# Kernel tuning notes

Measured on AMD Instinct MI355X. Metric: run time of the kernel, lower is better.

The kernel has to match this reference:

```python
"""Hybrid interleaved decoder trunk: 4 pre-norm residual layers.

Even layers use an HGRN2 gated linear recurrence (state expansion, learned
per-layer forget lower bound); odd layers use gated linear attention (GLA,
low-rank data-dependent key-dim decay). Both are evaluated in chunkwise form.
In every layer the token mixer shares one combined input projection with a
4-head cross-attention into 256 memory tokens; the two head-group outputs are
concatenated and mapped back by one output projection. Every layer is followed
by a SwiGLU FFN, and the trunk ends with a final RMSNorm.

Inputs:  x (BATCH, SEQ, D_MODEL), mem (BATCH, 256, D_MODEL), plus weights.
Output:  (BATCH, SEQ, D_MODEL).
"""
import jax, jax.numpy as jnp
from jax import lax

D_MODEL = 2048
BATCH = 2
SEQ = 8192
DEPTH = 4

N_MEM = 256
NUM_MIXERS = 2
N_A = (DEPTH + 1) // 2
N_B = DEPTH // 2
MIX_WIDTH = (3 * D_MODEL) // 4
XA_HEADS = 4
XA_WIDTH = D_MODEL - MIX_WIDTH
XA_DIM = XA_WIDTH // XA_HEADS
HGRN_HEAD_DIM = 128
HGRN_HEADS = MIX_WIDTH // HGRN_HEAD_DIM
GLA_HEADS = 4
GLA_KEY_WIDTH = MIX_WIDTH // 2
GLA_DK = GLA_KEY_WIDTH // GLA_HEADS
GLA_DV = MIX_WIDTH // GLA_HEADS
GLA_GATE_RANK = 16
GLA_GATE_NORMALIZER = 16.0
CHUNK = 64
D_FF = ((8 * D_MODEL // 3 + 255) // 256) * 256
EPS = 1e-6
HGRN_IN = 4 * MIX_WIDTH + XA_WIDTH
GLA_IN = 2 * GLA_KEY_WIDTH + 2 * MIX_WIDTH + GLA_GATE_RANK + XA_WIDTH


def _rmsnorm(x, gain):
    xf = x.astype(jnp.float32)
    y = xf * lax.rsqrt(jnp.mean(xf * xf, axis=-1, keepdims=True) + EPS)
    return (y * gain.astype(jnp.float32)).astype(x.dtype)


def _split_heads(t, n_heads):
    return t.reshape(t.shape[:-1] + (n_heads, t.shape[-1] // n_heads))


def _chunk_gated_linear_attention(q, k, v, log_a):
    """S_t = diag(exp(log_a_t)) S_{t-1} + k_t v_t^T ; o_t = S_t^T q_t, causal.
    q, k, log_a: (B, T, H, dk) float32; v: (B, T, H, dv) float32 -> (B, T, H, dv).
    """
    b, t, h, dk = q.shape
    dv = v.shape[-1]
    n = t // CHUNK

    def to_chunks(u):
        return u.reshape(b, n, CHUNK, h, u.shape[-1]).transpose(1, 0, 3, 2, 4)

    mask = jnp.tril(jnp.ones((CHUNK, CHUNK), dtype=bool))

    def step(state, inp):
        qc, kc, vc, gc = inp
        cum = jnp.cumsum(gc, axis=2)
        inter = jnp.einsum('bhtd,bhde->bhte', qc * jnp.exp(cum), state)
        diff = cum[:, :, :, None, :] - cum[:, :, None, :, :]
        decay = jnp.exp(jnp.where(mask[:, :, None], diff, -jnp.inf))
        scores = jnp.einsum('bhtd,bhsd,bhtsd->bhts', qc, kc, decay)
        intra = jnp.einsum('bhts,bhse->bhte', scores, vc)
        last = cum[:, :, -1, :]
        new_state = jnp.exp(last)[..., None] * state + jnp.einsum(
            'bhsd,bhse->bhde', kc * jnp.exp(last[:, :, None, :] - cum), vc)
        return new_state, inter + intra

    s0 = jnp.zeros((b, h, dk, dv), jnp.float32)
    _, out = lax.scan(step, s0, (to_chunks(q), to_chunks(k), to_chunks(v), to_chunks(log_a)))
    return out.transpose(1, 0, 3, 2, 4).reshape(b, t, h, dv)


def _gated_head_norm(o, gain, gate_raw, n_heads):
    """Per-head RMSNorm of the mixer readout times a SiLU output gate."""
    of = o * lax.rsqrt(jnp.mean(o * o, axis=-1, keepdims=True) + EPS) * gain.astype(jnp.float32)
    gate = jax.nn.silu(_split_heads(gate_raw.astype(jnp.float32), n_heads))
    y = of * gate
    return y.reshape(y.shape[:2] + (n_heads * y.shape[-1],))


def _hgrn2_mixer(hn, w_in, lb, onorm):
    """HGRN2: f = lb + (1-lb) sigmoid(W_f x); S_t = diag(f) S + (1-f) i^T; o = S^T q."""
    f32 = jnp.float32
    proj = hn @ w_in
    q, f, i, g, xq = jnp.split(proj, [MIX_WIDTH, 2 * MIX_WIDTH, 3 * MIX_WIDTH, 4 * MIX_WIDTH], axis=-1)
    f = lb + (1.0 - lb) * jax.nn.sigmoid(f.astype(f32))
    log_f = jnp.log(f)
    k = 1.0 - f
    q = jax.nn.silu(q.astype(f32))
    o = _chunk_gated_linear_attention(
        _split_heads(q, HGRN_HEADS), _split_heads(k, HGRN_HEADS),
        _split_heads(i.astype(f32), HGRN_HEADS), _split_heads(log_f, HGRN_HEADS))
    y = _gated_head_norm(o, onorm, g, HGRN_HEADS)
    return y.astype(hn.dtype), xq


def _gla_mixer(hn, w_in, w_gk, b_gk, onorm):
    """GLA: low-rank key-dim decay alpha = exp(logsigmoid(x W1 W2 + b) / 16)."""
    f32 = jnp.float32
    proj = hn @ w_in
    kw, w, r = GLA_KEY_WIDTH, MIX_WIDTH, GLA_GATE_RANK
    q, k, v, g, gk_low, xq = jnp.split(
        proj, [kw, 2 * kw, 2 * kw + w, 2 * kw + 2 * w, 2 * kw + 2 * w + r], axis=-1)
    log_a = jax.nn.log_sigmoid((gk_low @ w_gk + b_gk).astype(f32)) / GLA_GATE_NORMALIZER
    q = q.astype(f32) * (GLA_DK ** -0.5)
    o = _chunk_gated_linear_attention(
        _split_heads(q, GLA_HEADS), _split_heads(k.astype(f32), GLA_HEADS),
        _split_heads(v.astype(f32), GLA_HEADS), _split_heads(log_a, GLA_HEADS))
    y = _gated_head_norm(o, onorm, g, GLA_HEADS)
    return y.astype(hn.dtype), xq


def _memory_attention(xq, mem_n, w_kv):
    """4-head cross-attention from every position into the fixed memory tokens."""
    f32 = jnp.float32
    k, v = jnp.split(mem_n @ w_kv, 2, axis=-1)
    q = _split_heads(xq, XA_HEADS).astype(f32)
    k = _split_heads(k, XA_HEADS).astype(f32)
    v = _split_heads(v, XA_HEADS).astype(f32)
    s = jnp.einsum('bthd,bmhd->bhtm', q, k) * (XA_DIM ** -0.5)
    p = jax.nn.softmax(s, axis=-1)
    o = jnp.einsum('bhtm,bmhd->bthd', p, v)
    return o.reshape(o.shape[:2] + (XA_WIDTH,)).astype(xq.dtype)


def setup_inputs(seed: int = 0) -> dict:
    key = jax.random.key(seed)
    ks = jax.random.split(key, 20)
    f32 = jnp.float32

    def nrm(k, shape, scale):
        return jax.random.normal(k, shape, f32) * scale

    def gain(k, shape):
        return 1.0 + 0.02 * jax.random.normal(k, shape, f32)

    return {
        "x": jax.random.normal(ks[0], (BATCH, SEQ, D_MODEL), f32),
        "mem": jax.random.normal(ks[1], (BATCH, N_MEM, D_MODEL), f32),
        "norm_mix": gain(ks[2], (DEPTH, D_MODEL)),
        "norm_ffn": gain(ks[3], (DEPTH, D_MODEL)),
        "norm_mem": gain(ks[4], (D_MODEL,)),
        "norm_final": gain(ks[5], (D_MODEL,)),
        "hgrn_w_in": nrm(ks[6], (N_A, D_MODEL, HGRN_IN), D_MODEL ** -0.5),
        "hgrn_lb_logits": nrm(ks[7], (N_A, MIX_WIDTH), 0.5),
        "hgrn_onorm": gain(ks[8], (N_A, HGRN_HEAD_DIM)),
        "gla_w_in": nrm(ks[9], (N_B, D_MODEL, GLA_IN), D_MODEL ** -0.5),
        "gla_w_gk": nrm(ks[10], (N_B, GLA_GATE_RANK, GLA_KEY_WIDTH), GLA_GATE_RANK ** -0.5),
        "gla_b_gk": nrm(ks[11], (N_B, GLA_KEY_WIDTH), 0.01),
        "gla_onorm": gain(ks[12], (N_B, GLA_DV)),
        "w_mem_kv": nrm(ks[13], (DEPTH, D_MODEL, 2 * XA_WIDTH), D_MODEL ** -0.5),
        "w_out": nrm(ks[14], (DEPTH, D_MODEL, D_MODEL), D_MODEL ** -0.5),
        "w_gate_up": nrm(ks[15], (DEPTH, D_MODEL, 2 * D_FF), D_MODEL ** -0.5),
        "w_down": nrm(ks[16], (DEPTH, D_FF, D_MODEL), D_FF ** -0.5),
    }


def reference(x, mem, norm_mix, norm_ffn, norm_mem, norm_final,
              hgrn_w_in, hgrn_lb_logits, hgrn_onorm,
              gla_w_in, gla_w_gk, gla_b_gk, gla_onorm,
              w_mem_kv, w_out, w_gate_up, w_down):
    mem_n = _rmsnorm(mem, norm_mem)
    cs = jnp.cumsum(jax.nn.softmax(hgrn_lb_logits.astype(jnp.float32), axis=0), axis=0)
    lbs = cs - cs[0:1]

    h = x
    for layer in range(DEPTH):
        hn = _rmsnorm(h, norm_mix[layer])
        j = layer // NUM_MIXERS
        if layer % NUM_MIXERS == 0:
            y, xq = _hgrn2_mixer(hn, hgrn_w_in[j], lbs[j], hgrn_onorm[j])
        else:
            y, xq = _gla_mixer(hn, gla_w_in[j], gla_w_gk[j], gla_b_gk[j], gla_onorm[j])
        xa = _memory_attention(xq, mem_n, w_mem_kv[layer])
        h = h + jnp.concatenate([y, xa], axis=-1) @ w_out[layer]

        hn = _rmsnorm(h, norm_ffn[layer])
        gate, up = jnp.split(hn @ w_gate_up[layer], 2, axis=-1)
        h = h + (jax.nn.silu(gate) * up) @ w_down[layer]
    return _rmsnorm(h, norm_final)
```

## Files before the change

kernel.hip:

```cpp
#include <hip/hip_runtime.h>
#ifndef WGM_G4
#define WGM_G4 4
#endif
#ifndef WGM_G2
#define WGM_G2 4
#endif
#include <hip/hip_cooperative_groups.h>
#include <cstdio>
#include <cstdint>
namespace cg = cooperative_groups;
namespace pg8 {
#define PG8_LAS __attribute__((address_space(3)))
typedef unsigned short bf16_t;
typedef short bf16x8 __attribute__((ext_vector_type(8)));
typedef float f32x4 __attribute__((ext_vector_type(4)));
typedef unsigned u32x4 __attribute__((ext_vector_type(4)));
typedef unsigned u32x2 __attribute__((ext_vector_type(2)));
constexpr int BM = 256, BK = 64, HALF = 128, HTB = HALF * BK * 2  , STAGE_BYTES = 8 * HTB, NXCD = 8, WGM = 8;

__host__ __device__ __forceinline__ int lds_byte(int r, int c) { const int st = (r >> 4) * 2 + (c >> 5), rr = r & 15, cc = c & 31, ob = rr * 64 + cc * 2; return st * 1024 + (ob ^ (((ob >> 9) & 1) << 5)); }
__host__ __device__ __forceinline__ void stage_rc(int b, int& R, int& C) { const int st = b / 1024, sb = b % 1024, swz = sb ^ (((sb >> 9) & 1) << 5); R = (st >> 1) * 16 + swz / 64; C = (st & 1) * 32 + (swz % 64) / 2; }
__host__ __device__ __forceinline__ int perm32(int rho) { const int n = rho >> 4, i = rho & 15; return 8 * (i >> 2) + 4 * n + (i & 3); }

struct Unit { int pm, pn; };
// ... 5 lines not shown
    __host__ __device__ bool next(int i, Unit& u) const {
        const long L = (long)i * G + c; if (L >= nwg) return false;
        int wgid = (int)L; { const int q = nwg / NXCD, r = nwg % NXCD, xcd = wgid % NXCD, off = wgid / NXCD; wgid = (xcd < r ? xcd * (q + 1) : r * (q + 1) + (xcd - r) * q) + off; }
        const int nig = wgm * nN, gid = wgid / nig, fm = gid * wgm, gsz = (nM - fm) < wgm ? (nM - fm) : wgm;
        u.pm = fm + ((wgid % nig) % gsz); u.pn = (wgid % nig) / gsz; return true;
    }
    __device__ __forceinline__ void a_ready(const Unit&) const {}
    __device__ __forceinline__ void done(const Unit&) const {}
};
__device__ __forceinline__ unsigned cvt_pk_bf16(float lo, float hi) { unsigned r; asm volatile("v_cvt_pk_bf16_f32 %0, %1, %2" : "=v"(r) : "v"(lo), "v"(hi)); return r; }
constexpr float RMS_EPS = 1e-6f;
__device__ __forceinline__ float row_rstd(const float* ssqp, int row, int fq) {
    const float* pr = ssqp + (size_t)row * 32 + 8 * fq; const f32x4 a = *(const f32x4*)pr, b = *(const f32x4*)(pr + 4);
    float s = ((a[0] + a[1]) + (a[2] + a[3])) + ((b[0] + b[1]) + (b[2] + b[3]));
    s += __shfl_xor(s, 16); s += __shfl_xor(s, 32);
    return rsqrtf(s * (1.0f / 2048.0f) + RMS_EPS);
}
__device__ __forceinline__ float fsilu(float g) { return g * __builtin_amdgcn_rcpf(1.0f + __builtin_amdgcn_exp2f(-1.44269504f * g)); }
template <bool SCALE> struct EpiScaleBf16 {
    static constexpr bool PERM = true, AFTER_DRAIN = false;
    bf16_t* O; int ldc; const float* ssq;
    __device__ __forceinline__ void operator()(const f32x4 (&acc)[2][2][4][2], const Unit& u, int wr, int wc, int fr, int fq) const {
        const int row0 = u.pm * BM + wr * 64 + fr, col0 = u.pn * BM + wc * 32 + 8 * fq;
#pragma unroll
        for (int ai = 0; ai < 2; ++ai)
#pragma unroll
            for (int m = 0; m < 4; ++m) {
                const int row = row0 + ai * HALF + m * 16;
                float r = 1.0f; if (SCALE) r = row_rstd(ssq, row, fq);
                bf16_t* rowp = O + (size_t)row * ldc + col0;
#pragma unroll
                for (int bj = 0; bj < 2; ++bj) { const f32x4 v0 = acc[ai][bj][m][0] * r, v1 = acc[ai][bj][m][1] * r;
                    u32x4 w; w.x = cvt_pk_bf16(v0[0], v0[1]); w.y = cvt_pk_bf16(v0[2], v0[3]); w.z = cvt_pk_bf16(v1[0], v1[1]); w.w = cvt_pk_bf16(v1[2], v1[3]);
                    *(u32x4*)(rowp + bj * HALF) = w; }
            }
    }
};
struct EpiSwiglu {
    static constexpr bool PERM = true, AFTER_DRAIN = false;
    bf16_t* O; int ldo; const float* ssq;
    __device__ __forceinline__ void operator()(const f32x4 (&acc)[2][2][4][2], const Unit& u, int wr, int wc, int fr, int fq) const {
        const int row0 = u.pm * BM + wr * 64 + fr, col0 = u.pn * HALF + wc * 32 + 8 * fq;
#pragma unroll
        for (int ai = 0; ai < 2; ++ai)
#pragma unroll
            for (int m = 0; m < 4; ++m) {
                const int row = row0 + ai * HALF + m * 16;
                const float r = row_rstd(ssq, row, fq);
                float y[8];
#pragma unroll
                for (int n = 0; n < 2; ++n)
#pragma unroll
                    for (int j = 0; j < 4; ++j) { const float g = acc[ai][0][m][n][j] * r, up = acc[ai][1][m][n][j] * r; y[n * 4 + j] = fsilu(g) * up; }
                u32x4 w; w.x = cvt_pk_bf16(y[0], y[1]); w.y = cvt_pk_bf16(y[2], y[3]); w.z = cvt_pk_bf16(y[4], y[5]); w.w = cvt_pk_bf16(y[6], y[7]);
                *(u32x4*)(O + (size_t)row * ldo + col0) = w;
            }
    }
};
struct EpiResid {
    static constexpr bool PERM = false, AFTER_DRAIN = false;
    const float* Hin; float* Hout; bf16_t* HB; float* ssq;
    __device__ __forceinline__ void operator()(const f32x4 (&acc)[2][2][4][2], const Unit& u, int wr, int wc, int fr, int fq) const {
        const int row0 = u.pm * BM + wr * 64 + fr, col0 = u.pn * BM + wc * 32 + 4 * fq;
#pragma unroll
        for (int ai = 0; ai < 2; ++ai)
#pragma unroll
            for (int m = 0; m < 4; ++m) {
                const int row = row0 + ai * HALF + m * 16; const size_t off = (size_t)row * 2048 + col0; float ss = 0.f;
#pragma unroll
                for (int bj = 0; bj < 2; ++bj)
#pragma unroll
                    for (int n = 0; n < 2; ++n) { const size_t o = off + bj * HALF + n * 16;
                        const f32x4 h = *(const f32x4*)(Hin + o) + acc[ai][bj][m][n];
                        *(f32x4*)(Hout + o) = h;
                        u32x2 w; w.x = cvt_pk_bf16(h[0], h[1]); w.y = cvt_pk_bf16(h[2], h[3]); *(u32x2*)(HB + o) = w;
                        ss += (h[0] * h[0] + h[1] * h[1]) + (h[2] * h[2] + h[3] * h[3]); }
                ss += __shfl_xor(ss, 16); ss += __shfl_xor(ss, 32);
                if (fq == 0) ssq[(size_t)row * 32 + u.pn * 4 + wc] = ss;
                if ((m & 3) == 3) asm volatile("" ::: "memory");
            }
    }
};
struct EpiResidBf {
    static constexpr bool PERM = false, AFTER_DRAIN = false;
    bf16_t* HB; float* ssq;
    __device__ __forceinline__ void operator()(const f32x4 (&acc)[2][2][4][2], const Unit& u, int wr, int wc, int fr, int fq) const {
        const int row0 = u.pm * BM + wr * 64 + fr, col0 = u.pn * BM + wc * 32 + 4 * fq;
#pragma unroll
        for (int ai = 0; ai < 2; ++ai)
#pragma unroll
            for (int m = 0; m < 4; ++m) {
                const int row = row0 + ai * HALF + m * 16; const size_t off = (size_t)row * 2048 + col0; float ss = 0.f;
#pragma unroll
                for (int bj = 0; bj < 2; ++bj)
#pragma unroll
                    for (int n = 0; n < 2; ++n) { const size_t o = off + bj * HALF + n * 16;
                        const u32x2 hw = *(const u32x2*)(HB + o);
                        const float h0 = __uint_as_float(hw.x << 16) + acc[ai][bj][m][n][0], h1 = __uint_as_float(hw.x & 0xffff0000u) + acc[ai][bj][m][n][1];
                        const float h2 = __uint_as_float(hw.y << 16) + acc[ai][bj][m][n][2], h3 = __uint_as_float(hw.y & 0xffff0000u) + acc[ai][bj][m][n][3];
                        u32x2 w; w.x = cvt_pk_bf16(h0, h1); w.y = cvt_pk_bf16(h2, h3); *(u32x2*)(HB + o) = w;
                        const float r0 = __uint_as_float(w.x << 16), r1 = __uint_as_float(w.x & 0xffff0000u), r2 = __uint_as_float(w.y << 16), r3 = __uint_as_float(w.y & 0xffff0000u);
                        ss += (r0 * r0 + r1 * r1) + (r2 * r2 + r3 * r3); }
                ss += __shfl_xor(ss, 16); ss += __shfl_xor(ss, 32);
                if (fq == 0) ssq[(size_t)row * 32 + u.pn * 4 + wc] = ss;
            }
    }
};
template <class Epi, class Sched, bool ALIGN_EPI = false, bool SP2 = false>
__device__ __forceinline__ void gemm_phase(PG8_LAS unsigned char* lds, const Gemm g, const Sched& S, const Epi& E) {
    int tid_raw = threadIdx.x; asm volatile("" : "+v"(tid_raw));
    const int tid = tid_raw, wid = __builtin_amdgcn_readfirstlane(tid >> 6), lane = tid & 63, wr = wid >> 2, wc = wid & 3, fr = lane & 15, fq = lane >> 4;
    const int K = g.K, nt = K / BK;
    unsigned voffA[2], voffB[2];
#pragma unroll
    for (int i = 0; i < 2; ++i) { int R, C; stage_rc(tid * 16 + i * 8192, R, C); const int Rb = Epi::PERM ? ((R & ~31) + perm32(R & 31)) : R;
        voffA[i] = (unsigned)(R * K + C) * 2u; voffB[i] = (unsigned)(Rb * K + C) * 2u; }
    const size_t kstep = (size_t)(BK * 2);
    const size_t hstep = (size_t)HALF * K * 2;
    const size_t tstep = 2 * hstep;
    const unsigned ldsw = (unsigned)wid * 1024u;
    const int aoff = lds_byte(wr * 64 + fr, fq * 8), boff = lds_byte(wc * 32 + fr, fq * 8);
#define PG8_SA(b, h) (((b) * 2 + (h)) * HTB)
#define PG8_SB(b, h) ((4 + (b) * 2 + (h)) * HTB)
#define PG8_STAGE(bufoff, gbase, voff) do { _Pragma("unroll") for (int _i = 0; _i < 2; ++_i) \
        __builtin_amdgcn_global_load_lds((const unsigned*)((const char*)(gbase) + (voff)[_i]), (PG8_LAS unsigned*)(lds + (bufoff) + ldsw + _i * 8192), 16, 0, 0); } while (0)
#define PG8_LDA(dst, b, h) do { _Pragma("unroll") for (int m = 0; m < 4; ++m) _Pragma("unroll") for (int k = 0; k < 2; ++k) dst[m][k] = *(const PG8_LAS bf16x8*)(lds + PG8_SA(b, h) + aoff + m * 2048 + k * 1024); } while (0)
#define PG8_LDB(dst, b, h) do { _Pragma("unroll") for (int n = 0; n < 2; ++n) _Pragma("unroll") for (int k = 0; k < 2; ++k) dst[n][k] = *(const PG8_LAS bf16x8*)(lds + PG8_SB(b, h) + boff + n * 2048 + k * 1024); } while (0)
#define PG8_MMA(ai, bj, At, Bt) do { __builtin_amdgcn_s_setprio(1); _Pragma("unroll") for (int m = 0; m < 4; ++m) _Pragma("unroll") for (int n = 0; n < 2; ++n) _Pragma("unroll") for (int k = 0; k < 2; ++k) \
        acc[ai][bj][m][n] = __builtin_amdgcn_mfma_f32_16x16x32_bf16(Bt[n][k], At[m][k], acc[ai][bj][m][n], 0, 0, 0); __builtin_amdgcn_s_setprio(0); } while (0)
#define PG8_WAIT_V(n) asm volatile("s_waitcnt vmcnt(" #n ")" ::: "memory")
#define PG8_WAIT_L(n) asm volatile("s_waitcnt lgkmcnt(" #n ")" ::: "memory")
#define PG8_BAR __builtin_amdgcn_s_barrier()
#define PG8_SCHED __builtin_amdgcn_sched_barrier(0)
    Unit cur, nxt; int ui = 0;
    if (!S.next(0, cur)) return;
    f32x4 acc[2][2][4][2];
#pragma unroll
    for (int a = 0; a < 2; ++a)
#pragma unroll
        for (int b = 0; b < 2; ++b)
#pragma unroll
            for (int m = 0; m < 4; ++m)
#pragma unroll
                for (int n = 0; n < 2; ++n) acc[a][b][m][n] = (f32x4){0.f, 0.f, 0.f, 0.f};
    bf16x8 At[4][2], B0[2][2], B1[2][2];
    const char* cA = (const char*)g.A + (size_t)cur.pm * tstep; const char* cB = (const char*)g.Bt + (size_t)cur.pn * tstep;
    S.a_ready(cur);
    if constexpr (SP2) {
        PG8_STAGE(PG8_SB(0, 0), cB, voffB); PG8_STAGE(PG8_SB(0, 1), cB + hstep, voffB); PG8_STAGE(PG8_SA(0, 0), cA, voffA); PG8_STAGE(PG8_SA(0, 1), cA + hstep, voffA);
        if (wr == 1) PG8_BAR;
        PG8_WAIT_V(2); PG8_BAR;
        PG8_STAGE(PG8_SB(1, 0), cB + kstep, voffB); PG8_STAGE(PG8_SA(1, 0), cA + kstep, voffA); PG8_STAGE(PG8_SB(1, 1), cB + hstep + kstep, voffB);
        PG8_WAIT_V(6); PG8_BAR;
    } else {
        PG8_STAGE(PG8_SB(0, 0), cB, voffB); PG8_STAGE(PG8_SA(0, 0), cA, voffA); PG8_STAGE(PG8_SB(0, 1), cB + hstep, voffB); PG8_STAGE(PG8_SA(0, 1), cA + hstep, voffA);
        if (wr == 1) PG8_BAR;
        PG8_WAIT_V(4); PG8_BAR;
        PG8_STAGE(PG8_SB(1, 0), cB + kstep, voffB); PG8_STAGE(PG8_SA(1, 0), cA + kstep, voffA); PG8_STAGE(PG8_SB(1, 1), cB + hstep + kstep, voffB);
        PG8_WAIT_V(6); PG8_BAR;
    }
    for (;;) {
        const bool has_next = S.next(ui + 1, nxt);
        const char* nA = has_next ? (const char*)g.A + (size_t)nxt.pm * tstep : cA; const char* nB = has_next ? (const char*)g.Bt + (size_t)nxt.pn * tstep : cB;
        for (int t = 0; t < nt; t += 2) {
            const bool last = (t == nt - 2);
            const char* a1 = cA + (size_t)(t + 1) * kstep;
            const char* a2 = last ? nA : cA + (size_t)(t + 2) * kstep; const char* b2 = last ? nB : cB + (size_t)(t + 2) * kstep;
            const char* a3 = a2 + kstep; const char* b3 = b2 + kstep;
            if (last && has_next) S.a_ready(nxt);
            if constexpr (SP2) {
            PG8_LDB(B0, 0, 0); PG8_LDB(B1, 0, 1); PG8_SCHED; PG8_LDA(At, 0, 0); PG8_STAGE(PG8_SA(1, 1), a1 + hstep, voffA);
            PG8_WAIT_V(8); PG8_WAIT_L(0); PG8_BAR; PG8_MMA(0, 0, At, B0); PG8_MMA(0, 1, At, B1); PG8_BAR; PG8_SCHED;
            PG8_LDA(At, 0, 1); PG8_STAGE(PG8_SB(0, 0), b2, voffB); PG8_STAGE(PG8_SB(0, 1), b2 + hstep, voffB); PG8_STAGE(PG8_SA(0, 0), a2, voffA);
            PG8_WAIT_V(8); PG8_WAIT_L(0); PG8_BAR; PG8_MMA(1, 0, At, B0); PG8_MMA(1, 1, At, B1); PG8_BAR; PG8_SCHED;
            PG8_LDB(B0, 1, 0); PG8_LDB(B1, 1, 1); PG8_SCHED; PG8_LDA(At, 1, 0); PG8_STAGE(PG8_SA(0, 1), a2 + hstep, voffA);
            PG8_WAIT_V(8); PG8_WAIT_L(0); PG8_BAR; PG8_MMA(0, 0, At, B0); PG8_MMA(0, 1, At, B1); PG8_BAR; PG8_SCHED;
            PG8_LDA(At, 1, 1); PG8_STAGE(PG8_SB(1, 0), b3, voffB); PG8_STAGE(PG8_SB(1, 1), b3 + hstep, voffB); PG8_STAGE(PG8_SA(1, 0), a3, voffA);
            PG8_WAIT_V(8); PG8_WAIT_L(0); PG8_BAR; PG8_MMA(1, 0, At, B0); PG8_MMA(1, 1, At, B1); PG8_BAR; PG8_SCHED;
            } else {
            PG8_LDB(B0, 0, 0); PG8_SCHED; PG8_LDA(At, 0, 0); PG8_STAGE(PG8_SA(1, 1), a1 + hstep, voffA);
            PG8_WAIT_L(8); PG8_BAR; PG8_WAIT_L(0); PG8_MMA(0, 0, At, B0); PG8_BAR; PG8_SCHED;
            PG8_LDB(B1, 0, 1); PG8_STAGE(PG8_SB(0, 0), b2, voffB);
            PG8_BAR; PG8_WAIT_L(0); PG8_MMA(0, 1, At, B1); PG8_BAR;
            PG8_LDA(At, 0, 1); PG8_STAGE(PG8_SA(0, 0), a2, voffA);
            PG8_BAR; PG8_WAIT_L(0); PG8_MMA(1, 0, At, B0); PG8_BAR; PG8_SCHED;
// ... 440 lines not shown
#pragma unroll
        for (int tb = 0; tb < 4; ++tb) bq[tb] = *(const LAS bf16x8*)(lds + QI_OFF + (16 * tb + fr) * RS + ks * 64 + g * 16);
#pragma unroll
        for (int x = 0; x < NS; ++x) {
            const int ea = 16 * (wave * NS + x) + fr, sl = ea >> 7, ei = ea & 127;
            bf16x8 afr; if (HG) afr = sfr[x][ks]; else afr = *(const bf16x8*)(p.us + (((size_t)c * 12 + h * NS + sl) * 128 + ei) * DK + ks * 32 + g * 8);
#pragma unroll
            for (int tb = 0; tb < 4; ++tb) acc[x][tb] = __builtin_amdgcn_mfma_f32_16x16x32_bf16(afr, bq[tb], acc[x][tb], 0, 0, 0);
        }
    }
#pragma unroll
    for (int ks = 0; ks < 2; ++ks) {
        bf16x8 bp[4];
#pragma unroll
        for (int tb = 0; tb < 4; ++tb) bp[tb] = *(const LAS bf16x8*)(lds + P_OFF + (16 * tb + fr) * TS + ks * 64 + g * 16);
#pragma unroll
        for (int x = 0; x < NS; ++x) {
            const int ea = 16 * (wave * NS + x) + fr, sl = ea >> 7, ei = ea & 127;
            bf16x8 afr; if (HG) afr = vfr[x][ks]; else afr = *(const bf16x8*)(p.vtg + (((size_t)c * 12 + h * NS + sl) * 128 + ei) * 64 + ks * 32 + g * 8);
#pragma unroll
            for (int tb = 0; tb < 4; ++tb) acc[x][tb] = __builtin_amdgcn_mfma_f32_16x16x32_bf16(afr, bp[tb], acc[x][tb], 0, 0, 0);
        }
    }
    LAS float* red = (LAS float*)(lds + RED_OFF);
#pragma unroll
    for (int tb = 0; tb < 4; ++tb) { float ss = 0.f;
#pragma unroll
        for (int x = 0; x < NS; ++x) ss += (acc[x][tb][0] * acc[x][tb][0] + acc[x][tb][1] * acc[x][tb][1]) + (acc[x][tb][2] * acc[x][tb][2] + acc[x][tb][3] * acc[x][tb][3]);
        ss += __shfl_xor(ss, 16); ss += __shfl_xor(ss, 32);
        if (g == 0) red[wave * 64 + 16 * tb + fr] = ss; }
    __syncthreads();
#pragma unroll
    for (int tb = 0; tb < 4; ++tb) { float tsum = 0.f;
#pragma unroll
        for (int w = 0; w < 8; ++w) tsum += red[w * 64 + 16 * tb + fr];
        const float rstd = rsqrtf(tsum * (1.0f / DV) + EPS); const int row = row0 + 16 * tb + fr;
#pragma unroll
        for (int x = 0; x < NS; ++x) { const int e0 = 16 * (wave * NS + x) + 4 * g;
            const u32x2 gw2 = gpre[x][tb]; const f32x4 gn = *(const f32x4*)(p.onorm + e0);
            const float g0 = bflo(gw2.x), g1 = bfhi(gw2.x), g2 = bflo(gw2.y), g3 = bfhi(gw2.y);
            const float y0 = acc[x][tb][0] * rstd * gn.x * pg8::fsilu(g0), y1 = acc[x][tb][1] * rstd * gn.y * pg8::fsilu(g1), y2 = acc[x][tb][2] * rstd * gn.z * pg8::fsilu(g2), y3 = acc[x][tb][3] * rstd * gn.w * pg8::fsilu(g3);
            u32x2 w; w.x = pk2(y0, y1); w.y = pk2(y2, y3); *(u32x2*)(p.cat + (size_t)row * D + h * DV + e0) = w; }
    }
}
template <bool HG> __device__ __forceinline__ void xa_item(const bf16* proj, const bf16* memk, const bf16* memvt, bf16* cat, int l, int wi, int lane) {
    typedef MC<HG> C; constexpr int LD = C::LD;
    const int tblk = wi >> 2, hd = wi & 3, fr = lane & 15, g = lane >> 4, b = tblk >> 9;
    bf16x8 qf[4];
#pragma unroll
    for (int ks = 0; ks < 4; ++ks) qf[ks] = *(const bf16x8*)(proj + (size_t)(16 * tblk + fr) * LD + C::XQOFF + hd * 128 + ks * 32 + g * 8);
    f32x4 st[16];
    const bf16* kb = memk + (size_t)(b * 256 + fr) * 2048 + l * 512 + hd * 128 + g * 8;
#pragma unroll
    for (int mb = 0; mb < 16; ++mb) { f32x4 a = (f32x4){0.f, 0.f, 0.f, 0.f};
#pragma unroll
        for (int ks = 0; ks < 4; ++ks) { const bf16x8 kf = *(const bf16x8*)(kb + (size_t)(16 * mb) * 2048 + ks * 32); a = __builtin_amdgcn_mfma_f32_16x16x32_bf16(kf, qf[ks], a, 0, 0, 0); }
        st[mb] = a; }
    float mx = -3.0e38f;
#pragma unroll
    for (int mb = 0; mb < 16; ++mb) mx = fmaxf(fmaxf(fmaxf(st[mb][0], st[mb][1]), fmaxf(st[mb][2], st[mb][3])), mx);
    mx = fmaxf(mx, __shfl_xor(mx, 16)); mx = fmaxf(mx, __shfl_xor(mx, 32));
    constexpr float SC = 0.08838834764831845f * 1.44269504f; float sum = 0.f;
#pragma unroll
    for (int mb = 0; mb < 16; ++mb)
#pragma unroll
        for (int r = 0; r < 4; ++r) { const float pz = __builtin_amdgcn_exp2f((st[mb][r] - mx) * SC); st[mb][r] = pz; sum += pz; }
    sum += __shfl_xor(sum, 16); sum += __shfl_xor(sum, 32);
    const float inv = __builtin_amdgcn_rcpf(sum);
    bf16x8 pf[8];
#pragma unroll
    for (int kk = 0; kk < 8; ++kk) { u32x4 w; w.x = pk2(st[2 * kk][0], st[2 * kk][1]); w.y = pk2(st[2 * kk][2], st[2 * kk][3]); w.z = pk2(st[2 * kk + 1][0], st[2 * kk + 1][1]); w.w = pk2(st[2 * kk + 1][2], st[2 * kk + 1][3]);
        pf[kk] = __builtin_bit_cast(bf16x8, w); }
    const bf16* vb = memvt + (size_t)(l * 512 + hd * 128 + fr) * 512 + b * 256 + 4 * g;
#pragma unroll
    for (int eb = 0; eb < 8; ++eb) { f32x4 o = (f32x4){0.f, 0.f, 0.f, 0.f};
#pragma unroll
        for (int kk = 0; kk < 8; ++kk) { const u32x2 v0 = *(const u32x2*)(vb + (size_t)(16 * eb) * 512 + 32 * kk), v1 = *(const u32x2*)(vb + (size_t)(16 * eb) * 512 + 32 * kk + 16);
            u32x4 w; w.x = v0.x; w.y = v0.y; w.z = v1.x; w.w = v1.y;
            o = __builtin_amdgcn_mfma_f32_16x16x32_bf16(__builtin_bit_cast(bf16x8, w), pf[kk], o, 0, 0, 0); }
        u32x2 w; w.x = pk2(o[0] * inv, o[1] * inv); w.y = pk2(o[2] * inv, o[3] * inv);
        *(u32x2*)(cat + (size_t)(16 * tblk + fr) * D + MIXW + hd * 128 + 16 * eb + 4 * g) = w; }
}

template <bool HG, class F> __device__ __forceinline__ void xa_phase(const bf16* proj, const bf16* memk, const bf16* memvt, bf16* cat, int l, LAS unsigned char* lds, int tid, int lane, int wave, int w0, const F& other) {
    typedef MC<HG> C; constexpr int LD = C::LD, KS = 272, VS = 528, K_OFF = 0, V_OFF = 256 * KS;
    static_assert(V_OFF + 128 * VS <= 140 * 1024, "XA LDS");
    const int bx = blockIdx.x, bh = bx & 7, b = bh >> 2, hd = bh & 3, part = bx >> 3;
#pragma unroll
    for (int i = 0; i < 8; ++i) { const int ci = tid + NTHR * i, m = ci >> 4, cj = ci & 15;
        *(LAS u32x4*)(lds + K_OFF + m * KS + cj * 16) = *(const u32x4*)(memk + (size_t)(b * 256 + m) * 2048 + l * 512 + hd * 128 + cj * 8); }
#pragma unroll
    for (int i = 0; i < 8; ++i) { const int ci = tid + NTHR * i, e = ci >> 5, cj = ci & 31;
        *(LAS u32x4*)(lds + V_OFF + e * VS + cj * 16) = *(const u32x4*)(memvt + (size_t)(l * 512 + hd * 128 + e) * 512 + b * 256 + cj * 8); }
    __syncthreads();
    const int fr = lane & 15, g = lane >> 4;
    if (wave < w0) other();
    else
    for (int j = wave - w0; j < 16; j += NWAVES - w0) {
        const int tblk = b * 512 + part * 16 + j;
        bf16x8 qf[4];
#pragma unroll
        for (int ks = 0; ks < 4; ++ks) qf[ks] = *(const bf16x8*)(proj + (size_t)(16 * tblk + fr) * LD + C::XQOFF + hd * 128 + ks * 32 + g * 8);
        f32x4 st[16];
#pragma unroll
        for (int mb = 0; mb < 16; ++mb) { f32x4 a = (f32x4){0.f, 0.f, 0.f, 0.f};
#pragma unroll
            for (int ks = 0; ks < 4; ++ks) { const bf16x8 kf = *(const LAS bf16x8*)(lds + K_OFF + (16 * mb + fr) * KS + ks * 64 + g * 16); a = __builtin_amdgcn_mfma_f32_16x16x32_bf16(kf, qf[ks], a, 0, 0, 0); }
            st[mb] = a; }
        float mx = -3.0e38f;
#pragma unroll
        for (int mb = 0; mb < 16; ++mb) mx = fmaxf(fmaxf(fmaxf(st[mb][0], st[mb][1]), fmaxf(st[mb][2], st[mb][3])), mx);
        mx = fmaxf(mx, __shfl_xor(mx, 16)); mx = fmaxf(mx, __shfl_xor(mx, 32));
        constexpr float SC = 0.08838834764831845f * 1.44269504f; float sum = 0.f;
#pragma unroll
        for (int mb = 0; mb < 16; ++mb)
#pragma unroll
            for (int q = 0; q < 4; ++q) { const float pz = __builtin_amdgcn_exp2f((st[mb][q] - mx) * SC); st[mb][q] = pz; sum += pz; }
        sum += __shfl_xor(sum, 16); sum += __shfl_xor(sum, 32);
        const float inv = __builtin_amdgcn_rcpf(sum);
        bf16x8 pf[8];
#pragma unroll
        for (int kk = 0; kk < 8; ++kk) { u32x4 w; w.x = pk2(st[2 * kk][0], st[2 * kk][1]); w.y = pk2(st[2 * kk][2], st[2 * kk][3]); w.z = pk2(st[2 * kk + 1][0], st[2 * kk + 1][1]); w.w = pk2(st[2 * kk + 1][2], st[2 * kk + 1][3]);
            pf[kk] = __builtin_bit_cast(bf16x8, w); }
#pragma unroll
        for (int eb = 0; eb < 8; ++eb) { f32x4 o = (f32x4){0.f, 0.f, 0.f, 0.f};
#pragma unroll
            for (int kk = 0; kk < 8; ++kk) { const LAS unsigned char* vp = lds + V_OFF + (16 * eb + fr) * VS + (32 * kk + 4 * g) * 2;
                const u32x2 v0 = *(const LAS u32x2*)vp, v1 = *(const LAS u32x2*)(vp + 32);
                u32x4 w; w.x = v0.x; w.y = v0.y; w.z = v1.x; w.w = v1.y;
                o = __builtin_amdgcn_mfma_f32_16x16x32_bf16(__builtin_bit_cast(bf16x8, w), pf[kk], o, 0, 0, 0); }
            u32x2 w; w.x = pk2(o[0] * inv, o[1] * inv); w.y = pk2(o[2] * inv, o[3] * inv);
            *(u32x2*)(cat + (size_t)(16 * tblk + fr) * D + MIXW + hd * 128 + 16 * eb + 4 * g) = w; }
    }
    __syncthreads();
}
#define RLX_AGENT __ATOMIC_RELAXED, __HIP_MEMORY_SCOPE_AGENT
#define XB_TMO      128
#define XB_XCNT(j)  (256  + 64 * (j))
#define XB_XSUB(j)  (1280 + 64 * (j))
#define XB_XGEN(j)  (2304 + 64 * (j))
#define XB_TOP      3328
#define XB_TOPGEN   3392
#define XCD_BAR_WORDS 3456
#define XB_SPIN_CAP (1u << 18)

__device__ __forceinline__ unsigned xb_ld(unsigned* p)              { return __hip_atomic_load(p, __ATOMIC_RELAXED, __HIP_MEMORY_SCOPE_AGENT); }
__device__ __forceinline__ unsigned xb_add(unsigned* p, unsigned v) { return __hip_atomic_fetch_add(p, v, __ATOMIC_RELAXED, __HIP_MEMORY_SCOPE_AGENT); }
__device__ __forceinline__ unsigned xb_xcc_id() { return (unsigned)__builtin_amdgcn_s_getreg((3 << 11) | 20) & 0xFu; }
#define XB_SPIN(cond, bar) do { unsigned _sp = 0; while (cond) { __builtin_amdgcn_s_sleep(1); \
    if ((++_sp & 255u) == 0u) { if (xb_ld(&(bar)[XB_TMO])) break; if (_sp > XB_SPIN_CAP) { atomicAdd(&(bar)[XB_TMO], 1u); break; } } } } while (0)

struct XcdBarrier {
    unsigned* bar; unsigned x;
    volatile LAS unsigned* st;
};

__device__ __forceinline__ XcdBarrier xcd_barrier_post(unsigned* bar, volatile LAS unsigned* st) {
    XcdBarrier b; b.bar = bar; b.x = xb_xcc_id(); b.st = st;
    if (threadIdx.x == 0) (void)xb_add(&bar[XB_XCNT(b.x)], 1u);
    return b;
}
__device__ __forceinline__ void xcd_barrier_complete(unsigned* bar, unsigned x, unsigned& nloc, unsigned& nx) {
    const unsigned G = gridDim.x * gridDim.y * gridDim.z;
    unsigned sum, cnt, mine, sp = 0u;
    for (;;) {
        sum = 0u; cnt = 0u; mine = 0u;
#pragma unroll
        for (unsigned j = 0; j < 16; ++j) { const unsigned c = xb_ld(&bar[XB_XCNT(j)]); sum += c; cnt += (c > 0u) ? 1u : 0u; mine = (j == x) ? c : mine; }
        if (sum == G) break;
        __builtin_amdgcn_s_sleep(1);
        if ((++sp & 255u) == 0u) { if (xb_ld(&bar[XB_TMO])) break; if (sp > XB_SPIN_CAP) { atomicAdd(&bar[XB_TMO], 1u); break; } }
    }
    nloc = mine > 0u ? mine : 1u; nx = cnt > 0u ? cnt : 1u;
}

__device__ __forceinline__ void xcd_barrier(const XcdBarrier& b) {
    asm volatile("s_waitcnt vmcnt(0)" ::: "memory");
    __syncthreads();
    if (threadIdx.x == 0) {
        unsigned* bar = b.bar;
        __builtin_amdgcn_s_waitcnt(0);
        unsigned nloc = b.st[0], nx = b.st[1];
        if (nloc == 0u) { xcd_barrier_complete(bar, b.x, nloc, nx); b.st[0] = nloc; b.st[1] = nx; }
        const unsigned old = xb_add(&bar[XB_XSUB(b.x)], 1u);
        const unsigned gen = old / nloc;
        if (old + 1u == (gen + 1u) * nloc) {
            __builtin_amdgcn_fence(__ATOMIC_RELEASE, "agent");
            asm volatile("s_waitcnt vmcnt(0)" ::: "memory");
            const unsigned og = xb_add(&bar[XB_TOP], 1u);
            const unsigned tg = og / nx;
            if (og + 1u == (tg + 1u) * nx) xb_add(&bar[XB_TOPGEN], 1u);
            else XB_SPIN(xb_ld(&bar[XB_TOPGEN]) == tg, bar);
            __builtin_amdgcn_fence(__ATOMIC_ACQUIRE, "agent");
            xb_add(&bar[XB_XGEN(b.x)], 1u);
            asm volatile("s_waitcnt vmcnt(0)" ::: "memory");
        } else {
            XB_SPIN(xb_ld(&bar[XB_XGEN(b.x)]) == gen, bar);
            __builtin_amdgcn_fence(__ATOMIC_ACQUIRE, "agent");
            asm volatile("s_waitcnt vmcnt(0)" ::: "memory");
        }
    }
    __syncthreads();
}

#ifndef REP_P0
#define REP_P0 1
#endif
#ifndef REP_SYNC
#define REP_SYNC 0
#endif
#ifndef H_BF16
#define H_BF16 1
#endif
#ifndef REP_M2
#define REP_M2 1
#endif
#ifndef REP_M1
#define REP_M1 1
#endif
#ifndef REP_XA
#define REP_XA 1
#endif
#ifndef REP_M3
#define REP_M3 1
#endif
#ifndef REP_G13
#define REP_G13 1
#endif
#ifndef MK_SKELETON
#define MK_SKELETON 0
#endif
template <class Epi> __device__ __forceinline__ void run_gemm(LAS unsigned char* lds, const bf16* A, const bf16* Bt, int Mr, int N, int K, int G, int c, const Epi& E, int wgm = 4) {
    pg8::Gemm g{A, Bt, Mr, N, K}; pg8::StaticOrder S; S.init(Mr, N, G, c, wgm);
    pg8::gemm_phase<Epi, pg8::StaticOrder, true, true>(lds, g, S, E);
}
template <bool HG> __device__ __forceinline__ void mixer_phases(const Args& a, const XcdBarrier& xbar, LAS unsigned char* lds, int l, int tid_, int lane_, int wave_) {
#define OPAQUE_TID() int tid = threadIdx.x; asm volatile("" : "+v"(tid)); const int lane = tid & 63, wave = __builtin_amdgcn_readfirstlane(tid >> 6);
    unsigned char* ws = a.ws; const int j = l >> 1, G = gridDim.x;
    MixP p; p.proj = (const bf16*)(ws + WS_PROJ); p.us = (bf16*)(ws + WS_US); p.vtg = (bf16*)(ws + WS_VTG); p.dec = (float*)(ws + WS_DEC); p.cat = (bf16*)(ws + WS_CAT);
    p.lb = a.hgrn_lb; p.wgk = a.gla_w_gk + (size_t)j * 16 * 768; p.bgk = a.gla_b_gk + j * 768; p.onorm = HG ? a.hgrn_onorm + j * 128 : a.gla_onorm + j * 384; p.j = j;
    const bool split = HG && G == 256;
#ifndef NO_M1
    if (split && blockIdx.x < 128) { pg8::EpiScaleBf16<true> E{(bf16*)(ws + WS_PROJ) + 6144, HG_IN, (const float*)(ws + WS_SSQ2) + (size_t)(2 * l) * M * 32};
        run_gemm(lds, (const bf16*)(ws + WS_HB), wt_in(ws, l) + (size_t)6144 * D, M, 512, D, 128, (int)blockIdx.x, E); }
    for (int rep = 0; rep < REP_M1; ++rep) { OPAQUE_TID(); M1Raw<HG> r;
        int it, step, end;
        if (split) { step = 1; if (blockIdx.x < 128) { it = blockIdx.x * 8; end = it + 8; } else { it = 1024 + (blockIdx.x - 128) * 16; end = it + 16; } }
        else { it = blockIdx.x; step = G; end = 256 * 12; }
        if (it < end) m1_load<HG>(p, it, tid, r);
        for (; it < end; it += step) m1_item<HG>(p, lds, it, it + step < end ? it + step : -1, r, tid, lane, wave);
        __syncthreads(); }
#endif
#ifndef NO_XA
    if (!split)
    for (int rep = 0; rep < REP_XA; ++rep) { OPAQUE_TID();
        if (G == 256) xa_phase<HG>(p.proj, (const bf16*)(ws + WS_MEMK), (const bf16*)(ws + WS_MEMVT), p.cat, l, lds, tid, lane, wave, 0, [] {});
        else for (int wi = blockIdx.x * NWAVES + wave; wi < 4096; wi += G * NWAVES) xa_item<HG>(p.proj, (const bf16*)(ws + WS_MEMK), (const bf16*)(ws + WS_MEMVT), p.cat, l, wi, lane); }
#endif
    xcd_barrier(xbar);
#ifndef NO_M2
    if (split) { OPAQUE_TID();
        xa_phase<HG>(p.proj, (const bf16*)(ws + WS_MEMK), (const bf16*)(ws + WS_MEMVT), p.cat, l, lds, tid, lane, wave, 3, [&] { m2_scan<HG>(p, blockIdx.x * NTHR + tid, G * NTHR); }); }
    else { OPAQUE_TID(); m2_scan<HG>(p, blockIdx.x * NTHR + tid, G * NTHR); }
#if REP_M2 > 1
    { OPAQUE_TID(); MixP p2 = p; p2.us = (bf16*)(ws + WS_END); m2_scan<HG>(p2, blockIdx.x * NTHR + tid, G * NTHR); }
#endif
#endif
    xcd_barrier(xbar);
#ifndef NO_M3
    for (int rep = 0; rep < REP_M3; ++rep) { OPAQUE_TID(); constexpr int N3 = 256 * MC<HG>::NH; M3Raw<HG> r; int it = blockIdx.x; if (it < N3) m3_load<HG>(p, it, tid, r);
        for (; it < N3; it += G) m3_item<HG>(p, lds, it, it + G < N3 ? it + G : -1, r, tid, lane, wave);
        __syncthreads(); }
#endif
    xcd_barrier(xbar);
}

__global__ void __launch_bounds__(NTHR, 2) trunk_fwd(Args a) {
    extern __shared__ __attribute__((aligned(16))) unsigned char lds_raw[];
    LAS unsigned char* lds = (LAS unsigned char*)lds_raw;
    cg::grid_group grid = cg::this_grid();
    const int tid = threadIdx.x, lane = tid & 63, wave = __builtin_amdgcn_readfirstlane(tid >> 6), G = gridDim.x, bx = blockIdx.x;
    unsigned char* ws = a.ws;
    float* ssq = (float*)(ws + WS_SSQ2); float* H = (float*)(ws + WS_H); bf16* HB = (bf16*)(ws + WS_HB); bf16* CAT = (bf16*)(ws + WS_CAT); bf16* PROJ = (bf16*)(ws + WS_PROJ); bf16* ACT = PROJ;
#ifndef NO_P0
    for (int rep = 0; rep < REP_P0; ++rep) p0_prologue(a, lds, tid, lane, wave);
#endif
    { unsigned* bw = (unsigned*)(ws + WS_BAR); if (bx == 0) for (int i = tid; i < XCD_BAR_WORDS; i += NTHR) bw[i] = 0u; if (tid < 2) ((volatile LAS unsigned*)(lds + LDS_CTL))[tid] = 0u; }
    grid.sync();
    const XcdBarrier xbar = xcd_barrier_post((unsigned*)(ws + WS_BAR), (volatile LAS unsigned*)(lds + LDS_CTL));
#ifndef NO_PKV
    if (bx >= G - 32 && bx < G - 16) { pg8::EpiScaleBf16<false> E{(bf16*)(ws + WS_MEMK), 2048, nullptr}; run_gemm(lds, (const bf16*)(ws + WS_MEMN), (const bf16*)(ws + WS_WTK), MMEM, 2048, D, 16, bx - (G - 32), E); }
    else if (bx >= G - 16) { pg8::EpiScaleBf16<false> E{(bf16*)(ws + WS_MEMVT), 512, nullptr}; run_gemm(lds, (const bf16*)(ws + WS_WTV), (const bf16*)(ws + WS_MEMN), 2048, MMEM, D, 16, bx - (G - 16), E); }
#endif
#pragma unroll 1
    for (int l = 0; l < DEPTH; ++l) {
#ifndef NO_G1
        for (int rep = 0; rep < REP_G13; ++rep) { pg8::EpiScaleBf16<true> E{PROJ, n_in(l), ssq + (size_t)(2 * l) * M * 32}; run_gemm(lds, HB, wt_in(ws, l), M, (!(l & 1) && G == 256) ? 6144 : n_in(l), D, G, bx, E); }
#endif
        xcd_barrier(xbar);
        if (l & 1) mixer_phases<false>(a, xbar, lds, l, tid, lane, wave); else mixer_phases<true>(a, xbar, lds, l, tid, lane, wave);
#ifndef NO_G2
#if H_BF16
        { pg8::EpiResidBf E{HB, ssq + (size_t)(2 * l + 1) * M * 32}; run_gemm(lds, CAT, wt_out(ws, l), M, D, D, G, bx, E, WGM_G2); }
#else
        { pg8::EpiResid E{l == 0 ? a.x : H, H, HB, ssq + (size_t)(2 * l + 1) * M * 32}; run_gemm(lds, CAT, wt_out(ws, l), M, D, D, G, bx, E); }
#endif
#endif
        xcd_barrier(xbar);
        for (int rep = 0; rep < REP_SYNC; ++rep) xcd_barrier(xbar);
#ifndef NO_G3
        for (int rep = 0; rep < REP_G13; ++rep) { pg8::EpiSwiglu E{ACT, DFF, ssq + (size_t)(2 * l + 1) * M * 32}; run_gemm(lds, HB, wt_gu(ws, l), M, 2 * DFF, D, G, bx, E); }
#endif
        xcd_barrier(xbar);
#ifndef NO_G4
#if H_BF16
        { pg8::EpiResidBf E{HB, ssq + (size_t)(2 * l + 2) * M * 32}; run_gemm(lds, ACT, wt_down(ws, l), M, D, DFF, G, bx, E, WGM_G4); }
#else
        { pg8::EpiResid E{H, H, HB, ssq + (size_t)(2 * l + 2) * M * 32}; run_gemm(lds, ACT, wt_down(ws, l), M, D, DFF, G, bx, E); }
#endif
#endif
        xcd_barrier(xbar);
    }
    for (int m = bx * NWAVES + wave; m < M; m += G * NWAVES) {
        const float r = rsqrtf(wave_sum(lane < 32 ? ssq[((size_t)8 * M + m) * 32 + lane] : 0.f) * (1.0f / D) + EPS);
        const f32x4* hr = (const f32x4*)(H + (size_t)m * D) + lane; const u32x2* hb = (const u32x2*)(HB + (size_t)m * D) + lane; const f32x4* gr = (const f32x4*)a.norm_final + lane; f32x4* o = (f32x4*)(a.out + (size_t)m * D) + lane;
#pragma unroll
        for (int jj = 0; jj < 8; ++jj) { f32x4 v; if (H_BF16) { const u32x2 w = hb[64 * jj]; v = (f32x4){bflo(w.x), bfhi(w.x), bflo(w.y), bfhi(w.y)}; } else v = hr[64 * jj]; const f32x4 gg = gr[64 * jj]; o[64 * jj] = (f32x4){v.x * r * gg.x, v.y * r * gg.y, v.z * r * gg.z, v.w * r * gg.w}; }
    }
}

extern "C" void kernel_launch(void* const* d_in, const int* in_sizes, int n_in_, void* d_out, int out_size, void* d_ws, size_t ws_size, hipStream_t stream) {
    static int grid = 0;
    if (grid == 0) {
        if (n_in_ != 17 || in_sizes[0] != M * D || out_size != M * D || ws_size < WS_END) { fprintf(stderr, "kernel_launch: unexpected shapes (n_in %d, in0 %d, out %d, ws %zu < %zu)\n", n_in_, n_in_ > 0 ? in_sizes[0] : -1, out_size, ws_size, (size_t)WS_END); grid = -1; return; }
        int dev = 0, cus = 0, per_cu = 0;
        hipGetDevice(&dev); hipDeviceGetAttribute(&cus, hipDeviceAttributeMultiprocessorCount, dev);
        if (hipFuncSetAttribute((const void*)trunk_fwd, hipFuncAttributeMaxDynamicSharedMemorySize, LDS_BYTES) != hipSuccess) { fprintf(stderr, "kernel_launch: hipFuncSetAttribute failed\n"); grid = -1; return; }
        if (hipOccupancyMaxActiveBlocksPerMultiprocessor(&per_cu, (const void*)trunk_fwd, NTHR, LDS_BYTES) != hipSuccess || per_cu < 1) { fprintf(stderr, "kernel_launch: occupancy query says %d blocks per CU\n", per_cu); per_cu = 1; }
        (void)hipGetLastError();
        grid = cus;
    }
    if (grid < 0) return;
    Args a{};
    a.x = (const float*)d_in[0]; a.mem = (const float*)d_in[1]; a.norm_mix = (const float*)d_in[2]; a.norm_ffn = (const float*)d_in[3]; a.norm_mem = (const float*)d_in[4]; a.norm_final = (const float*)d_in[5];
    a.hgrn_w_in = (const float*)d_in[6]; a.hgrn_lb = (const float*)d_in[7]; a.hgrn_onorm = (const float*)d_in[8]; a.gla_w_in = (const float*)d_in[9]; a.gla_w_gk = (const float*)d_in[10]; a.gla_b_gk = (const float*)d_in[11];
    a.gla_onorm = (const float*)d_in[12]; a.w_mem_kv = (const float*)d_in[13]; a.w_out = (const float*)d_in[14]; a.w_gate_up = (const float*)d_in[15]; a.w_down = (const float*)d_in[16];
// ... 6 lines not shown
```

Baseline: 7.597 ms.

## Serialize scan and cross-attention in split mode; widen residual epilogue stores

```diff
diff --git a/kernel.hip b/kernel.hip
--- a/kernel.hip
+++ b/kernel.hip
@@ -111,25 +111,27 @@
     }
 };
 struct EpiResidBf {
-    static constexpr bool PERM = false, AFTER_DRAIN = false;
+    static constexpr bool PERM = true, AFTER_DRAIN = false;
     bf16_t* HB; float* ssq;
     __device__ __forceinline__ void operator()(const f32x4 (&acc)[2][2][4][2], const Unit& u, int wr, int wc, int fr, int fq) const {
-        const int row0 = u.pm * BM + wr * 64 + fr, col0 = u.pn * BM + wc * 32 + 4 * fq;
+        const int row0 = u.pm * BM + wr * 64 + fr, col0 = u.pn * BM + wc * 32 + 8 * fq;
 #pragma unroll
         for (int ai = 0; ai < 2; ++ai)
 #pragma unroll
             for (int m = 0; m < 4; ++m) {
                 const int row = row0 + ai * HALF + m * 16; const size_t off = (size_t)row * 2048 + col0; float ss = 0.f;
 #pragma unroll
-                for (int bj = 0; bj < 2; ++bj)
-#pragma unroll
-                    for (int n = 0; n < 2; ++n) { const size_t o = off + bj * HALF + n * 16;
-                        const u32x2 hw = *(const u32x2*)(HB + o);
-                        const float h0 = __uint_as_float(hw.x << 16) + acc[ai][bj][m][n][0], h1 = __uint_as_float(hw.x & 0xffff0000u) + acc[ai][bj][m][n][1];
-                        const float h2 = __uint_as_float(hw.y << 16) + acc[ai][bj][m][n][2], h3 = __uint_as_float(hw.y & 0xffff0000u) + acc[ai][bj][m][n][3];
-                        u32x2 w; w.x = cvt_pk_bf16(h0, h1); w.y = cvt_pk_bf16(h2, h3); *(u32x2*)(HB + o) = w;
-                        const float r0 = __uint_as_float(w.x << 16), r1 = __uint_as_float(w.x & 0xffff0000u), r2 = __uint_as_float(w.y << 16), r3 = __uint_as_float(w.y & 0xffff0000u);
+                for (int bj = 0; bj < 2; ++bj) { const size_t o = off + bj * HALF;
+                    const u32x4 hw = *(const u32x4*)(HB + o); u32x4 w;
+#pragma unroll
+                    for (int n = 0; n < 2; ++n) { const unsigned h01 = n ? hw.z : hw.x, h23 = n ? hw.w : hw.y;
+                        const float h0 = __uint_as_float(h01 << 16) + acc[ai][bj][m][n][0], h1 = __uint_as_float(h01 & 0xffff0000u) + acc[ai][bj][m][n][1];
+                        const float h2 = __uint_as_float(h23 << 16) + acc[ai][bj][m][n][2], h3 = __uint_as_float(h23 & 0xffff0000u) + acc[ai][bj][m][n][3];
+                        const unsigned w01 = cvt_pk_bf16(h0, h1), w23 = cvt_pk_bf16(h2, h3);
+                        if (n) { w.z = w01; w.w = w23; } else { w.x = w01; w.y = w23; }
+                        const float r0 = __uint_as_float(w01 << 16), r1 = __uint_as_float(w01 & 0xffff0000u), r2 = __uint_as_float(w23 << 16), r3 = __uint_as_float(w23 & 0xffff0000u);
                         ss += (r0 * r0 + r1 * r1) + (r2 * r2 + r3 * r3); }
+                    *(u32x4*)(HB + o) = w; }
                 ss += __shfl_xor(ss, 16); ss += __shfl_xor(ss, 32);
                 if (fq == 0) ssq[(size_t)row * 32 + u.pn * 4 + wc] = ss;
             }
@@ -736,7 +738,7 @@
         *(u32x2*)(cat + (size_t)(16 * tblk + fr) * D + MIXW + hd * 128 + 16 * eb + 4 * g) = w; }
 }
 
-template <bool HG, class F> __device__ __forceinline__ void xa_phase(const bf16* proj, const bf16* memk, const bf16* memvt, bf16* cat, int l, LAS unsigned char* lds, int tid, int lane, int wave, int w0, const F& other) {
+template <bool HG> __device__ __forceinline__ void xa_phase(const bf16* proj, const bf16* memk, const bf16* memvt, bf16* cat, int l, LAS unsigned char* lds, int tid, int lane, int wave) {
     typedef MC<HG> C; constexpr int LD = C::LD, KS = 272, VS = 528, K_OFF = 0, V_OFF = 256 * KS;
     static_assert(V_OFF + 128 * VS <= 140 * 1024, "XA LDS");
     const int bx = blockIdx.x, bh = bx & 7, b = bh >> 2, hd = bh & 3, part = bx >> 3;
@@ -748,9 +750,7 @@
         *(LAS u32x4*)(lds + V_OFF + e * VS + cj * 16) = *(const u32x4*)(memvt + (size_t)(l * 512 + hd * 128 + e) * 512 + b * 256 + cj * 8); }
     __syncthreads();
     const int fr = lane & 15, g = lane >> 4;
-    if (wave < w0) other();
-    else
-    for (int j = wave - w0; j < 16; j += NWAVES - w0) {
+    for (int j = wave; j < 16; j += NWAVES) {
         const int tblk = b * 512 + part * 16 + j;
         bf16x8 qf[4];
 #pragma unroll
@@ -908,14 +908,13 @@
 #ifndef NO_XA
     if (!split)
     for (int rep = 0; rep < REP_XA; ++rep) { OPAQUE_TID();
-        if (G == 256) xa_phase<HG>(p.proj, (const bf16*)(ws + WS_MEMK), (const bf16*)(ws + WS_MEMVT), p.cat, l, lds, tid, lane, wave, 0, [] {});
+        if (G == 256) xa_phase<HG>(p.proj, (const bf16*)(ws + WS_MEMK), (const bf16*)(ws + WS_MEMVT), p.cat, l, lds, tid, lane, wave);
         else for (int wi = blockIdx.x * NWAVES + wave; wi < 4096; wi += G * NWAVES) xa_item<HG>(p.proj, (const bf16*)(ws + WS_MEMK), (const bf16*)(ws + WS_MEMVT), p.cat, l, wi, lane); }
 #endif
     xcd_barrier(xbar);
 #ifndef NO_M2
-    if (split) { OPAQUE_TID();
-        xa_phase<HG>(p.proj, (const bf16*)(ws + WS_MEMK), (const bf16*)(ws + WS_MEMVT), p.cat, l, lds, tid, lane, wave, 3, [&] { m2_scan<HG>(p, blockIdx.x * NTHR + tid, G * NTHR); }); }
-    else { OPAQUE_TID(); m2_scan<HG>(p, blockIdx.x * NTHR + tid, G * NTHR); }
+    { OPAQUE_TID(); m2_scan<HG>(p, blockIdx.x * NTHR + tid, G * NTHR); }
+    if (split) { OPAQUE_TID(); xa_phase<HG>(p.proj, (const bf16*)(ws + WS_MEMK), (const bf16*)(ws + WS_MEMVT), p.cat, l, lds, tid, lane, wave); }
 #if REP_M2 > 1
     { OPAQUE_TID(); MixP p2 = p; p2.us = (bf16*)(ws + WS_END); m2_scan<HG>(p2, blockIdx.x * NTHR + tid, G * NTHR); }
 #endif
```

Result: no change. 7.515 ms (-1.1%).
